# Kernel tuning notes

Measured on AMD Instinct MI355X. Metric: run time of the kernel, lower is better.

Reference implementation:

```python
import math
import jax
import jax.numpy as jnp
from jax import lax


D_MODEL = 1024
BATCH = 8
SEQ = 4096
DEPTH = 2

GRID_W = 64
CTX_LEN = 256
HEAD_DIM = 64
ATTN_W = D_MODEL // 2
N_Q_HEADS = ATTN_W // HEAD_DIM
N_KV_HEADS = max(1, N_Q_HEADS // 4)
GQA_GROUP = N_Q_HEADS // N_KV_HEADS
KV_W = N_KV_HEADS * HEAD_DIM
ROPE_AXIS_DIM = HEAD_DIM // 2
ROPE_THETA = 10000.0
Q_BLOCK = 128
FOURIER_W = D_MODEL // 4
FOURIER_GROUPS = 4
FOURIER_GROUP_DIM = FOURIER_W // FOURIER_GROUPS
HYENA_W = D_MODEL - ATTN_W - FOURIER_W
HYENA_BANDS = 16
HYENA_EMB = 1 + 2 * HYENA_BANDS
HYENA_FILTER_W = 64
HYENA_FAST_DECAY = 0.3
HYENA_SLOW_DECAY = 1.5
HYENA_TARGET = 1e-2
MIX_W = ATTN_W + FOURIER_W + HYENA_W
Q0 = 0
K0 = ATTN_W
V0 = K0 + KV_W
F0 = V0 + KV_W
H0 = F0 + FOURIER_W
IN_W = H0 + 3 * HYENA_W
D_FF = int(math.ceil(8 * D_MODEL / 3 / 128)) * 128
NORM_EPS = 1e-6


def rmsnorm(x, g):
    xf = x.astype(jnp.float32)
    y = xf * lax.rsqrt(jnp.mean(xf * xf, axis=-1, keepdims=True) + NORM_EPS)
    return (y * g.astype(jnp.float32)).astype(x.dtype)


def dwconv3(u, w, b):
    up = jnp.pad(u, ((0, 0), (1, 1), (0, 0)))
    return up[:, :-2] * w[0] + up[:, 1:-1] * w[1] + up[:, 2:] * w[2] + b


def rope2d(x, ang_r, ang_c):
    def rot(xa, ang):
        cos = jnp.cos(ang)[:, None, :].astype(xa.dtype)
        sin = jnp.sin(ang)[:, None, :].astype(xa.dtype)
        x1, x2 = jnp.split(xa, 2, axis=-1)
        return jnp.concatenate([x1 * cos - x2 * sin, x2 * cos + x1 * sin], axis=-1)
    xr, xc = jnp.split(x, 2, axis=-1)
    return jnp.concatenate([rot(xr, ang_r), rot(xc, ang_c)], axis=-1)


def attend(q, k, v):
    s = jnp.einsum('bqhgd,bkhd->bhgqk', q, k).astype(jnp.float32) * (HEAD_DIM ** -0.5)
    p = jax.nn.softmax(s, axis=-1).astype(v.dtype)
    return jnp.einsum('bhgqk,bkhd->bqhgd', p, v)


def blocked_attention(q, k, v):
    B, L = q.shape[0], q.shape[1]
    nb = L // Q_BLOCK
    qb = q.reshape(B, nb, Q_BLOCK, N_KV_HEADS, GQA_GROUP, HEAD_DIM).swapaxes(0, 1)
    ob = lax.map(lambda qq: attend(qq, k, v), qb)
    return ob.swapaxes(0, 1).reshape(B, L, ATTN_W)


def fourier_mix(f, w):
    B, L, _ = f.shape
    fg = f.astype(jnp.float32).reshape(B, L, FOURIER_GROUPS, FOURIER_GROUP_DIM)
    y = jnp.fft.fft2(fg, axes=(1, 3), norm='ortho').real.astype(f.dtype)
    return y.reshape(B, L, FOURIER_W) @ w


def hyena_filter(L, w1, b1, fr1, w2, b2, fr2, w3):
    f32 = jnp.float32
    t = jnp.linspace(0.0, 1.0, L, dtype=f32)[:, None]
    bands = jnp.linspace(1e-4, HYENA_BANDS - 1, HYENA_BANDS, dtype=f32)
    ang = (2.0 * math.pi) * jnp.arange(L, dtype=f32)[:, None] / L * bands[None, :]
    z = jnp.concatenate([t, jnp.cos(ang), -jnp.sin(ang)], axis=-1)
    h = jnp.sin(fr1.astype(f32) * (z @ w1.astype(f32) + b1.astype(f32)))
    h = jnp.sin(fr2.astype(f32) * (h @ w2.astype(f32) + b2.astype(f32)))
    h = h @ w3.astype(f32)
    deltas = jnp.abs(jnp.linspace(math.log(HYENA_TARGET) / HYENA_SLOW_DECAY,
                                  math.log(HYENA_TARGET) / HYENA_FAST_DECAY, HYENA_W, dtype=f32))
    decay = jnp.exp(-t * deltas[None, :])
    h_fwd = h[:, :HYENA_W] * decay
    h_bwd = h[:, HYENA_W:] * decay
    two = jnp.concatenate([h_fwd, jnp.zeros((1, HYENA_W), f32), h_bwd[:0:-1]], axis=0)
    return two / jnp.sum(jnp.abs(two), axis=0, keepdims=True)


def hyena_longconv(u, filt, bias):
    L = u.shape[1]
    n = 2 * L
    uf = jnp.fft.rfft(u.astype(jnp.float32), n=n, axis=1)
    kf = jnp.fft.rfft(filt, n=n, axis=0)
    y = jnp.fft.irfft(uf * kf[None], n=n, axis=1)[:, :L]
    return (y + u.astype(jnp.float32) * bias.astype(jnp.float32)).astype(u.dtype)


def hyena_mix(p, conv_w, conv_b, filt, bias):
    uc = dwconv3(p, conv_w, conv_b)
    x0, x1, v = jnp.split(uc, 3, axis=-1)
    return x0 * hyena_longconv(x1 * v, filt, bias)


def conv_ffn(h, w_up, w_c, b_c, w_down):
    u = dwconv3(h @ w_up, w_c, b_c)
    gate, val = jnp.split(u, 2, axis=-1)
    return (jax.nn.silu(gate) * val) @ w_down


def setup_inputs(seed: int = 0) -> dict:
    key = jax.random.key(seed)
    ks = jax.random.split(key, 32)
    f32 = jnp.float32

    def nrm(k, shape, scale):
        return jax.random.normal(k, shape, f32) * scale

    def gain(k, shape):
        return 1.0 + 0.05 * jax.random.normal(k, shape, f32)

    return {
        'x': nrm(ks[0], (BATCH, SEQ, D_MODEL), 1.0),
        'c': nrm(ks[1], (BATCH, D_MODEL), 1.0),
        'ctx': nrm(ks[2], (BATCH, CTX_LEN, D_MODEL), 1.0),
        'c_ctx': nrm(ks[3], (D_MODEL,), 1.0),
        'w_mod': nrm(ks[4], (DEPTH, D_MODEL, 6 * D_MODEL), 0.5 * D_MODEL ** -0.5),
        'b_mod': nrm(ks[5], (DEPTH, 6 * D_MODEL), 0.02),
        'g_pre_mix': gain(ks[6], (DEPTH, D_MODEL)),
        'g_post_mix': gain(ks[7], (DEPTH, D_MODEL)),
        'g_pre_ffn': gain(ks[8], (DEPTH, D_MODEL)),
        'g_post_ffn': gain(ks[9], (DEPTH, D_MODEL)),
        'w_in': nrm(ks[10], (DEPTH, D_MODEL, IN_W), D_MODEL ** -0.5),
        'g_q': gain(ks[11], (DEPTH, HEAD_DIM)),
        'g_k': gain(ks[12], (DEPTH, HEAD_DIM)),
        'w_fourier': nrm(ks[13], (DEPTH, FOURIER_W, FOURIER_W), FOURIER_W ** -0.5),
        'w_hy_conv': nrm(ks[14], (DEPTH, 3, 3 * HYENA_W), 3 ** -0.5),
        'b_hy_conv': nrm(ks[15], (DEPTH, 3 * HYENA_W), 0.02),
        'hy_w1': nrm(ks[16], (DEPTH, HYENA_EMB, HYENA_FILTER_W), HYENA_EMB ** -0.5),
        'hy_b1': nrm(ks[17], (DEPTH, HYENA_FILTER_W), 0.1),
        'hy_fr1': gain(ks[18], (DEPTH, HYENA_FILTER_W)),
        'hy_w2': nrm(ks[19], (DEPTH, HYENA_FILTER_W, HYENA_FILTER_W), HYENA_FILTER_W ** -0.5),
        'hy_b2': nrm(ks[20], (DEPTH, HYENA_FILTER_W), 0.1),
        'hy_fr2': gain(ks[21], (DEPTH, HYENA_FILTER_W)),
        'hy_w3': nrm(ks[22], (DEPTH, HYENA_FILTER_W, 2 * HYENA_W), HYENA_FILTER_W ** -0.5),
        'hy_bias': nrm(ks[23], (DEPTH, HYENA_W), 0.1),
        'w_out': nrm(ks[24], (DEPTH, MIX_W, D_MODEL), MIX_W ** -0.5),
        'w_up': nrm(ks[25], (DEPTH, D_MODEL, 2 * D_FF), D_MODEL ** -0.5),
        'w_ffn_conv': nrm(ks[26], (DEPTH, 3, 2 * D_FF), 3 ** -0.5),
        'b_ffn_conv': nrm(ks[27], (DEPTH, 2 * D_FF), 0.02),
        'w_down': nrm(ks[28], (DEPTH, D_FF, D_MODEL), D_FF ** -0.5),
    }


def reference(x, c, ctx, c_ctx, w_mod, b_mod, g_pre_mix, g_post_mix, g_pre_ffn, g_post_ffn,
              w_in, g_q, g_k, w_fourier, w_hy_conv, b_hy_conv, hy_w1, hy_b1, hy_fr1,
              hy_w2, hy_b2, hy_fr2, hy_w3, hy_bias, w_out, w_up, w_ffn_conv, b_ffn_conv, w_down):
    B, L, _ = x.shape
    C = ctx.shape[1]
    ROWS = L // GRID_W
    row = jnp.repeat(jnp.arange(ROWS, dtype=jnp.float32), GRID_W)
    col = jnp.tile(jnp.arange(GRID_W, dtype=jnp.float32), ROWS)
    inv = ROPE_THETA ** (-jnp.arange(0, ROPE_AXIS_DIM, 2, dtype=jnp.float32) / ROPE_AXIS_DIM)
    ang_r = row[:, None] * inv[None, :]
    ang_c = col[:, None] * inv[None, :]

    for i in range(DEPTH):
        last = i == DEPTH - 1
        mod_x = (jax.nn.silu(c) @ w_mod[i] + b_mod[i])[:, None, :]
        mod_c = (jax.nn.silu(c_ctx) @ w_mod[i] + b_mod[i])[None, None, :]
        sh1, sc1, ga1, sh2, sc2, ga2 = jnp.split(mod_x, 6, axis=-1)
        csh1, csc1, cga1, csh2, csc2, cga2 = jnp.split(mod_c, 6, axis=-1)
        hy_params = (hy_w1[i], hy_b1[i], hy_fr1[i], hy_w2[i], hy_b2[i], hy_fr2[i], hy_w3[i])

        hx = rmsnorm(x, g_pre_mix[i]) * (1.0 + sc1) + sh1
        hc = rmsnorm(ctx, g_pre_mix[i]) * (1.0 + csc1) + csh1
        px = hx @ w_in[i]
        pc = hc @ (w_in[i][:, K0:F0] if last else w_in[i])
        pc_kv = pc if last else pc[..., K0:F0]

        kc = rmsnorm(pc_kv[..., :KV_W].reshape(B, C, N_KV_HEADS, HEAD_DIM), g_k[i])
        vc = pc_kv[..., KV_W:].reshape(B, C, N_KV_HEADS, HEAD_DIM)
        q = rope2d(rmsnorm(px[..., Q0:K0].reshape(B, L, N_Q_HEADS, HEAD_DIM), g_q[i]), ang_r, ang_c)
        k = rope2d(rmsnorm(px[..., K0:V0].reshape(B, L, N_KV_HEADS, HEAD_DIM), g_k[i]), ang_r, ang_c)
        v = px[..., V0:F0].reshape(B, L, N_KV_HEADS, HEAD_DIM)
        k_all = jnp.concatenate([kc, k], axis=1)
        v_all = jnp.concatenate([vc, v], axis=1)
        attn_x = blocked_attention(q.reshape(B, L, N_KV_HEADS, GQA_GROUP, HEAD_DIM), k_all, v_all)
        four_x = fourier_mix(px[..., F0:H0], w_fourier[i])
        hy_x = hyena_mix(px[..., H0:], w_hy_conv[i], b_hy_conv[i], hyena_filter(L, *hy_params), hy_bias[i])
        mix_x = jnp.concatenate([attn_x, four_x, hy_x], axis=-1) @ w_out[i]
        x = x + ga1 * rmsnorm(mix_x, g_post_mix[i])

        if not last:
            qc = rmsnorm(pc[..., Q0:K0].reshape(B, C, N_Q_HEADS, HEAD_DIM), g_q[i])
            attn_c = attend(qc.reshape(B, C, N_KV_HEADS, GQA_GROUP, HEAD_DIM), kc, vc).reshape(B, C, ATTN_W)
            four_c = fourier_mix(pc[..., F0:H0], w_fourier[i])
            hy_c = hyena_mix(pc[..., H0:], w_hy_conv[i], b_hy_conv[i], hyena_filter(C, *hy_params), hy_bias[i])
            mix_c = jnp.concatenate([attn_c, four_c, hy_c], axis=-1) @ w_out[i]
            ctx = ctx + cga1 * rmsnorm(mix_c, g_post_mix[i])

        fx = rmsnorm(x, g_pre_ffn[i]) * (1.0 + sc2) + sh2
        yx = conv_ffn(fx, w_up[i], w_ffn_conv[i], b_ffn_conv[i], w_down[i])
        x = x + ga2 * rmsnorm(yx, g_post_ffn[i])
        if not last:
            fc = rmsnorm(ctx, g_pre_ffn[i]) * (1.0 + csc2) + csh2
            yc = conv_ffn(fc, w_up[i], w_ffn_conv[i], b_ffn_conv[i], w_down[i])
            ctx = ctx + cga2 * rmsnorm(yc, g_post_ffn[i])

    return x
```

## Files before the change

### kernel.hip

```cpp
#define MK_REP 0
#include <hip/hip_runtime.h>
#include <hip/hip_cooperative_groups.h>
#include <hip/hip_bf16.h>
#include <cstdio>
#include <cstdint>
#include <cmath>
namespace cg = cooperative_groups;
__device__ __forceinline__ int mk_tid() { int t = threadIdx.x; asm volatile("" : "+v"(t)); return t; }
namespace pg8 {
#define PG8_LAS __attribute__((address_space(3)))
typedef unsigned short bf16_t;
typedef short bf16x8 __attribute__((ext_vector_type(8)));
typedef float f32x4 __attribute__((ext_vector_type(4)));
typedef unsigned u32x4 __attribute__((ext_vector_type(4)));
constexpr int BM = 256, BK = 64, HALF = 128, HTB = HALF * BK * 2  , STAGE_BYTES = 8 * HTB, NXCD = 8, WGM = 8;

__host__ __device__ __forceinline__ int lds_byte(int r, int c) { const int st = (r >> 4) * 2 + (c >> 5), rr = r & 15, cc = c & 31, ob = rr * 64 + cc * 2; return st * 1024 + (ob ^ (((ob >> 9) & 1) << 5)); }
__host__ __device__ __forceinline__ void stage_rc(int b, int& R, int& C) { const int st = b / 1024, sb = b % 1024, swz = sb ^ (((sb >> 9) & 1) << 5); R = (st >> 1) * 16 + swz / 64; C = (st & 1) * 32 + (swz % 64) / 2; }
__host__ __device__ __forceinline__ int perm32(int rho) { const int n = rho >> 4, i = rho & 15; return 8 * (i >> 2) + 4 * n + (i & 3); }

struct Unit { int pm, pn; };
struct Gemm { const bf16_t* A; const bf16_t* Bt; int M, N, K; };

struct StaticOrder {
// ... 322 lines not shown
    for(int i=0;i<4;++i){const int row=i*8+(lane>>3),ch=lane&7; const u32x4 v=*(const u32x4*)(stg+row*64+ch*8); *(u32x4*)(Ow+(long)row*OPITCH+ch*8)=v;} }
  asm volatile("s_waitcnt lgkmcnt(0)\n\ts_barrier":::"memory");
  #undef DMA_K
  #undef DMA_V
  #undef CMASK
  #undef START
  #undef RESC
  #undef ROT
}
#undef SBAR
#undef WAIT_BAR
}

namespace mk {
using pg8::bf16_t; using pg8::f32x4; using pg8::Unit; using pg8::cvt_pk_bf16;
#define LAS __attribute__((address_space(3)))
typedef unsigned u32x2 __attribute__((ext_vector_type(2)));
typedef unsigned u32x4 __attribute__((ext_vector_type(4)));
typedef float f32x2 __attribute__((ext_vector_type(2)));
typedef short bf16x8 __attribute__((ext_vector_type(8)));
typedef float f32x16 __attribute__((ext_vector_type(16)));

constexpr int DM = 1024, NB = 8, SL = 4096, CL = 256, ML = NB * SL, MC = NB * CL, MT = ML + MC;
constexpr int INW = 1792, DFF = 2816, UPW = 5632, MIXK = 1280, KVP = 128, QP = 512, KVB = SL + CL;
constexpr int HALF_A = 16384;
constexpr float EPS = 1e-6f;
constexpr float QSCALE = 0.125f * 1.4426950408889634f;

constexpr size_t MiB = 1u << 20;
constexpr size_t WS_CTL = 0;
constexpr size_t WS_MODP = 1 * MiB;
constexpr size_t WS_MOD = 5 * MiB;
constexpr size_t WS_T = 6 * MiB;
constexpr size_t WS_TW = 7 * MiB;
constexpr size_t WS_W = 8 * MiB;
constexpr size_t W_LAYER = 24 * MiB;
constexpr size_t WS_ADFT = 56 * MiB;
constexpr size_t WS_ADFTC = 88 * MiB;
constexpr size_t WS_KF = 89 * MiB;
constexpr size_t WS_KFC = 121 * MiB;
constexpr size_t WS_CX = 122 * MiB;
constexpr size_t WS_XN = 130 * MiB;
constexpr size_t WS_TMP = 198 * MiB;
constexpr size_t WS_Q = WS_TMP;
constexpr size_t WS_K = WS_TMP + 34 * MiB;
constexpr size_t WS_V = WS_TMP + 43 * MiB;
constexpr size_t WS_FT = WS_TMP + 52 * MiB;
constexpr size_t WS_FTC = WS_TMP + 68 * MiB;
constexpr size_t WS_PT = WS_TMP + 69 * MiB;
constexpr size_t WS_PTC = WS_TMP + 117 * MiB;
constexpr size_t WS_MIX = WS_TMP + 120 * MiB;
constexpr size_t WS_HRAW = WS_TMP + 206 * MiB;
constexpr size_t WS_U = WS_TMP;
constexpr size_t WS_G = WS_TMP + 198 * MiB;
constexpr size_t WS_END = WS_TMP + 297 * MiB;

struct Params { const float* in[29]; float* out; unsigned char* ws; int ph_lo, ph_hi; };
enum { I_X = 0, I_C, I_CTX, I_CCTX, I_WMOD, I_BMOD, I_GPREMIX, I_GPOSTMIX, I_GPREFFN, I_GPOSTFFN, I_WIN, I_GQ, I_GK, I_WF, I_WHC, I_BHC,
       I_HW1, I_HB1, I_HFR1, I_HW2, I_HB2, I_HFR2, I_HW3, I_HBIAS, I_WOUT, I_WUP, I_WFC, I_BFC, I_WDOWN };

__device__ __forceinline__ unsigned f2bf(float f) { unsigned u = __builtin_bit_cast(unsigned, f); return (u + 0x7fffu + ((u >> 16) & 1u)) >> 16; }
__device__ __forceinline__ unsigned pk2(float lo, float hi) { return f2bf(lo) | (f2bf(hi) << 16); }
__device__ __forceinline__ float bflo(unsigned w) { return __uint_as_float(w << 16); }
__device__ __forceinline__ float bfhi(unsigned w) { return __uint_as_float(w & 0xffff0000u); }
__device__ __forceinline__ float bf2f(bf16_t h) { return __uint_as_float((unsigned)h << 16); }
__device__ __forceinline__ float wave_sum(float v) {
#pragma unroll
    for (int o = 1; o < 64; o <<= 1) v += __shfl_xor(v, o);
    return v;
}

struct EpiPlain {
    static constexpr bool PERM = true, AFTER_DRAIN = false;
    bf16_t* O; int ldc;
    __device__ __forceinline__ void operator()(const f32x4 (&acc)[2][2][4][2], const Unit& u, int wr, int wc, int fr, int fq) const {
        const int row0 = u.pm * 256 + wr * 64 + fr; const int col0 = u.pn * 256 + wc * 32 + 8 * fq;
#pragma unroll
        for (int ai = 0; ai < 2; ++ai)
#pragma unroll
            for (int m = 0; m < 4; ++m) { bf16_t* rowp = O + (size_t)(row0 + ai * 128 + m * 16) * ldc + col0;
#pragma unroll
                for (int bj = 0; bj < 2; ++bj) { const f32x4 v0 = acc[ai][bj][m][0], v1 = acc[ai][bj][m][1];
                    u32x4 w; w.x = cvt_pk_bf16(v0[0], v0[1]); w.y = cvt_pk_bf16(v0[2], v0[3]); w.z = cvt_pk_bf16(v1[0], v1[1]); w.w = cvt_pk_bf16(v1[2], v1[3]);
                    *(u32x4*)(rowp + bj * 128) = w; } }
    }
};

struct EpiFourier {
    static constexpr bool PERM = true, AFTER_DRAIN = false;
    bf16_t* MIXp; int Lh; int rowbase0; int rowstride;
    __device__ __forceinline__ void operator()(const f32x4 (&acc)[2][2][4][2], const Unit& u, int wr, int wc, int fr, int fq) const {
        asm volatile("" : "+v"(fr), "+v"(fq), "+s"(wr), "+s"(wc));
        const int b = u.pn; const int len = 2 * Lh; const int rb = rowbase0 + b * rowstride;
#pragma unroll
        for (int ai = 0; ai < 2; ++ai)
#pragma unroll
            for (int m = 0; m < 4; ++m) {
                const int r = u.pm * 256 + ai * 128 + wr * 64 + m * 16 + fr;
                const bool isS = r > Lh; const int k = isS ? r - Lh : r;
                const bool edge = (k == 0) || (k == Lh);
#pragma unroll
                for (int bj = 0; bj < 2; ++bj) { const f32x4 v0 = acc[ai][bj][m][0], v1 = acc[ai][bj][m][1];
                    const int ch = bj * 128 + wc * 32 + 8 * fq;
                    u32x4 w; w.x = cvt_pk_bf16(v0[0], v0[1]); w.y = cvt_pk_bf16(v0[2], v0[3]); w.z = cvt_pk_bf16(v1[0], v1[1]); w.w = cvt_pk_bf16(v1[2], v1[3]);
                    const int col = 512 + (isS ? 256 : 0) + ch;
                    *(u32x4*)(MIXp + (size_t)(rb + k) * MIXK + col) = w;
                    if (!edge) { u32x4 wm = w; if (isS) { wm.x ^= 0x80008000u; wm.y ^= 0x80008000u; wm.z ^= 0x80008000u; wm.w ^= 0x80008000u; }
// ... 43 lines not shown
                    f32x4 cs = (f32x4){1.f, 1.f, 1.f, 1.f}, sn = (f32x4){0.f, 0.f, 0.f, 0.f};
                    if (!isctx) { cs = *(const f32x4*)(rope + p * 16 + 4 * fq); sn = *(const f32x4*)(rope + 1024 + p * 16 + 4 * fq); }
                    const size_t qrow = (size_t)pm * 256 + rl;
                    const size_t kvrow = isctx ? (size_t)b * KVB + rl : (size_t)b * KVB + CL + t;
#pragma unroll
                    for (int bj = 0; bj < 2; ++bj) {
                        if (pn == 2 && bj == 1) {
#pragma unroll
                            for (int n = 0; n < 2; ++n) { const f32x4 x = acc[ai][bj][m][n]; u32x2 w; w.x = cvt_pk_bf16(x[0], x[1]); w.y = cvt_pk_bf16(x[2], x[3]);
                                *(u32x2*)(V + kvrow * KVP + wc * 32 + 16 * n + 4 * fq) = w; }
                        } else {
                            const float ssq = xch[(rl * 2 + bj) * 4 + wc] + xch[(rl * 2 + bj) * 4 + (wc ^ 1)];
                            const float rstd = rsqrtf(ssq * (1.0f / 64.0f) + EPS) * osc;
                            const f32x4 y1 = acc[ai][bj][m][0] * rstd * g1, y2 = acc[ai][bj][m][1] * rstd * g2;
                            const f32x4 o1 = y1 * cs - y2 * sn, o2 = y2 * cs + y1 * sn;
                            u32x2 w1, w2; w1.x = cvt_pk_bf16(o1[0], o1[1]); w1.y = cvt_pk_bf16(o1[2], o1[3]); w2.x = cvt_pk_bf16(o2[0], o2[1]); w2.y = cvt_pk_bf16(o2[2], o2[3]);
                            bf16_t* dst = (pn == 2) ? (K + kvrow * KVP + wc * 32 + 4 * fq) : (Q + qrow * QP + pn * 256 + bj * 128 + wc * 32 + 4 * fq);
                            *(u32x2*)dst = w1; *(u32x2*)(dst + 16) = w2;
                        }
                    }
                    asm volatile("" ::: "memory"); __builtin_amdgcn_sched_barrier(0);
                }
        }
#ifndef T_NOTR
        else {
            const int NC = (pn == 3) ? 256 : 768; const int cb = (pn == 3) ? 0 : (pn - 4) * 256;
            bf16_t* base; int tl;
            if (isctx) { base = ((pn == 3) ? fTc : PTc) + (size_t)b * NC * CL; tl = CL; }
            else { base = ((pn == 3) ? fT : PT) + (size_t)b * NC * SL + tbase; tl = SL; }
            const int lane = fq * 16 + fr;
            LAS bf16_t* stg = (LAS bf16_t*)((LAS unsigned char*)xch + 8192) + (wr * 4 + wc) * 1152;
#pragma unroll
            for (int ai = 0; ai < 2; ++ai)
#pragma unroll
                for (int bj = 0; bj < 2; ++bj)
#pragma unroll
                    for (int n = 0; n < 2; ++n) {
#pragma unroll
                        for (int m = 0; m < 4; ++m) { const f32x4 x = acc[ai][bj][m][n];
#pragma unroll
                            for (int j = 0; j < 4; ++j) stg[(4 * fq + j) * 72 + m * 16 + fr] = (bf16_t)f2bf(x[j]); }
                        asm volatile("s_waitcnt lgkmcnt(0)" ::: "memory");
                        bf16_t* dst = base + (size_t)(cb + bj * 128 + wc * 32 + 16 * n) * tl + ai * 128 + wr * 64;
#pragma unroll
                        for (int i = 0; i < 2; ++i) { const int v = lane + 64 * i, col = v >> 3, k = v & 7;
                            const u32x4 w = *(const LAS u32x4*)(stg + col * 72 + k * 8);
                            *(u32x4*)(dst + (size_t)col * tl + 8 * k) = w; }
                        asm volatile("s_waitcnt lgkmcnt(0)" ::: "memory");
                    }
        }
#endif
    }
};

struct OneUnit { int pm, pn;
    __device__ __forceinline__ bool next(int i, Unit& u) const { if (i > 0) return false; u.pm = pm; u.pn = pn; return true; }
    __device__ __forceinline__ void a_ready(const Unit&) const {}
    __device__ __forceinline__ void done(const Unit&) const {}
};

constexpr int AT_K = 0, AT_V = 16384, AT_WS = 32768, AT_OST = 32768 + 2048;
__device__ __forceinline__ void attn_unit(const bf16_t* Qu, const bf16_t* Kh, const bf16_t* Vh, bf16_t* Ou, int NT, char* shm) {
    using namespace attn_body;
    const int tid = mk_tid(), lane = tid & 63, r32 = lane & 31, hi = lane >> 5; const int wid = __builtin_amdgcn_readfirstlane(tid >> 6);
    const unsigned lds0 = (unsigned)(uintptr_t)shm;
    float* wsf = (float*)(shm + AT_WS) + wid * 64;
    const bf16_t* ksrc = Kh + (size_t)lane * KVP + wid * 8;
    const bf16_t* vsrc = Vh + (size_t)(16 * (wid & 3) + (lane >> 2)) * KVP + (wid >> 2) * 32 + (lane & 3) * 8;
    const unsigned kdst = lds0 + AT_K + wid * 1024, vdst = lds0 + AT_V + wid * 1024;
#define DMA_K(t, slot) glds16(ksrc + (size_t)(t) * 64 * KVP, (unsigned)__builtin_amdgcn_readfirstlane(kdst + (slot)))
#define DMA_V(t, slot) glds16(vsrc + (size_t)(t) * 64 * KVP, (unsigned)__builtin_amdgcn_readfirstlane(vdst + (slot)))
    const int vb0 = (int)(lds0 + AT_V) + ((lane >> 4) & 1) * 32 + (lane & 3) * 8 + (4 * hi + ((lane & 15) >> 2)) * 64;
    DMA_K(0, 0); DMA_V(0, 0);
    const bf16_t* Qw = Qu + (size_t)(wid * 32) * QP;
    bf16x8 qr[4];
#pragma unroll
    for (int d0 = 0; d0 < 4; ++d0) qr[d0] = *reinterpret_cast<const bf16x8*>(&Qw[(size_t)r32 * QP + d0 * 16 + hi * 8]);
    float mrun = -INFINITY, l_reg = 0.f; f32x16 o[2]; o[0] = f32x16{}; o[1] = f32x16{};
    f32x16 zero16 = f32x16{};
    for (int t = 0; t < NT; ++t) {
        const int buf = (t & 1) * 8192;
        if (t + 1 < NT) { DMA_K(t + 1, buf ^ 8192); DMA_V(t + 1, buf ^ 8192); asm volatile("s_waitcnt vmcnt(2)\n\ts_barrier" ::: "memory"); }
        else { asm volatile("s_waitcnt vmcnt(0)\n\ts_barrier" ::: "memory"); }
        f32x16 p0, p1;
        qkt(p0, p1, shm + AT_K + buf, qr, zero16, r32, hi);
        float rm = p0[0];
#pragma unroll
        for (int r = 1; r < 16; ++r) rm = fmaxf(rm, p0[r]);
#pragma unroll
        for (int r = 0; r < 16; ++r) rm = fmaxf(rm, p1[r]);
        rm = fmaxf(rm, __shfl_xor(rm, 32));
        const float mnew = fmaxf(mrun, rm);
        const float f = __builtin_amdgcn_exp2f(mrun - mnew);
        mrun = mnew;
        float sacc = 0.f;
#pragma unroll
        for (int r = 0; r < 16; ++r) { p0[r] = __builtin_amdgcn_exp2f(p0[r] - mnew); p1[r] = __builtin_amdgcn_exp2f(p1[r] - mnew); sacc += p0[r] + p1[r]; }
        l_reg = l_reg * f + sacc;
        if (hi == 0) wsf[r32] = f;
        asm volatile("s_waitcnt lgkmcnt(0)" ::: "memory");
#pragma unroll
        for (int r = 0; r < 16; ++r) { const float fr_ = wsf[crow(r, hi)]; o[0][r] *= fr_; o[1][r] *= fr_; }
        u32x4 pw0, pw1, pw2, pw3;
        pw0 = (u32x4){cvtpk_s(p0[0], p0[1]), cvtpk_s(p0[2], p0[3]), cvtpk_s(p0[4], p0[5]), cvtpk_s(p0[6], p0[7])};
        pw1 = (u32x4){cvtpk_s(p0[8], p0[9]), cvtpk_s(p0[10], p0[11]), cvtpk_s(p0[12], p0[13]), cvtpk_s(p0[14], p0[15])};
        pw2 = (u32x4){cvtpk_s(p1[0], p1[1]), cvtpk_s(p1[2], p1[3]), cvtpk_s(p1[4], p1[5]), cvtpk_s(p1[6], p1[7])};
// ... 166 lines not shown
                s += (y[j].x * y[j].x + y[j].y * y[j].y) + (y[j].z * y[j].z + y[j].w * y[j].w); }
            const float rstd = rsqrtf(wave_sum(s) * (1.0f / DM) + EPS);
            float* xo = isctx ? xc_out + (size_t)(row - ML) * DM : xl_out + (size_t)row * DM;
#pragma unroll
            for (int j = 0; j < 4; ++j) { const f32x4 g = *(const f32x4*)(gpost + 4 * lane + 256 * j); const f32x4 ga = *(const f32x4*)(modA + (size_t)mb * 6144 + ga_off + 4 * lane + 256 * j);
                v[j] = v[j] + ga * (y[j] * rstd * g); *(f32x4*)(xo + 4 * lane + 256 * j) = v[j]; }
        }
        if (XN) {
            float s = 0.f;
#pragma unroll
            for (int j = 0; j < 4; ++j) s += (v[j].x * v[j].x + v[j].y * v[j].y) + (v[j].z * v[j].z + v[j].w * v[j].w);
            const float rstd = rsqrtf(wave_sum(s) * (1.0f / DM) + EPS);
#pragma unroll
            for (int j = 0; j < 4; ++j) { const f32x4 g = *(const f32x4*)(gpre + 4 * lane + 256 * j); const f32x4 sc = *(const f32x4*)(modB + (size_t)mb * 6144 + sc_off + 4 * lane + 256 * j);
                const f32x4 sh = *(const f32x4*)(modB + (size_t)mb * 6144 + sh_off + 4 * lane + 256 * j);
                const f32x4 o = (v[j] * rstd * g) * (1.0f + sc) + sh; u32x2 w; w.x = pk2(o.x, o.y); w.y = pk2(o.z, o.w);
                *(u32x2*)(XN + (size_t)row * DM + 4 * lane + 256 * j) = w; }
        }
    }
}

__device__ __forceinline__ void glu_pass(int blk, int nblk, int tid, int r0, int nrows, const bf16_t* U, bf16_t* G, const float* wc, const float* bc) {
    const int nitems = nrows / 8;
    for (int it = blk; it < nitems; it += nblk) {
        for (int p = tid; p < 8 * 352; p += 512) {
            const int rl = it * 8 + p / 352, vc = p % 352, j0 = vc * 8; const int r = r0 + rl;
            int t, len; if (r >= ML) { t = (r - ML) & (CL - 1); len = CL; } else { t = r & (SL - 1); len = SL; }
            const bool hm = t > 0, hp = t < len - 1;
            const bf16_t* ur = U + (size_t)rl * UPW + j0;
            const u32x4 z4 = (u32x4){0u, 0u, 0u, 0u};
            const u32x4 g0 = *(const u32x4*)ur, gm = hm ? *(const u32x4*)(ur - UPW) : z4, gp = hp ? *(const u32x4*)(ur + UPW) : z4;
            const u32x4 v0 = *(const u32x4*)(ur + DFF), vm = hm ? *(const u32x4*)(ur + DFF - UPW) : z4, vp = hp ? *(const u32x4*)(ur + DFF + UPW) : z4;
            unsigned outw[4];
#pragma unroll
            for (int q = 0; q < 4; ++q) {
                float res[2];
#pragma unroll
                for (int h = 0; h < 2; ++h) {
                    const int j = j0 + 2 * q + h;
                    const float a_m = h ? bfhi(gm[q]) : bflo(gm[q]), a_0 = h ? bfhi(g0[q]) : bflo(g0[q]), a_p = h ? bfhi(gp[q]) : bflo(gp[q]);
                    const float c_m = h ? bfhi(vm[q]) : bflo(vm[q]), c_0 = h ? bfhi(v0[q]) : bflo(v0[q]), c_p = h ? bfhi(vp[q]) : bflo(vp[q]);
                    const float cg = a_m * wc[j] + a_0 * wc[UPW + j] + a_p * wc[2 * UPW + j] + bc[j];
                    const float cv = c_m * wc[DFF + j] + c_0 * wc[UPW + DFF + j] + c_p * wc[2 * UPW + DFF + j] + bc[DFF + j];
                    const float sg = cg / (1.0f + __expf(-cg));
                    res[h] = sg * cv;
                }
                outw[q] = pk2(res[0], res[1]);
            }
            *(u32x4*)(G + (size_t)rl * DFF + j0) = (u32x4){outw[0], outw[1], outw[2], outw[3]};
        }
    }
}

__device__ __forceinline__ void transpose_item(const float* W, int ldw, bf16_t* WT, int ldt, int nblk, int item, LAS float* scr, int lane) {
    const int kb = item / nblk, nb = item % nblk, k0 = 64 * kb, n0 = 32 * nb;
#pragma unroll 8
    for (int i = 0; i < 32; ++i) { const int kk = 2 * i + (lane >> 5); scr[kk * 33 + (lane & 31)] = W[(size_t)(k0 + kk) * ldw + n0 + (lane & 31)]; }
    asm volatile("s_waitcnt lgkmcnt(0)" ::: "memory");
    const int c = lane & 7;
#pragma unroll
    for (int j = 0; j < 4; ++j) { const int n = (lane >> 3) + 8 * j; const LAS float* s = scr + (8 * c) * 33 + n;
        u32x4 o; o.x = pk2(s[0 * 33], s[1 * 33]); o.y = pk2(s[2 * 33], s[3 * 33]); o.z = pk2(s[4 * 33], s[5 * 33]); o.w = pk2(s[6 * 33], s[7 * 33]);
        *(u32x4*)(WT + (size_t)(n0 + n) * ldt + k0 + 8 * c) = o; }
    asm volatile("s_waitcnt lgkmcnt(0)" ::: "memory");
}
}

using namespace mk;
typedef const __attribute__((address_space(4))) Params* KP;
__device__ __forceinline__ KP kp_get() { KP p = (KP)__builtin_amdgcn_kernarg_segment_ptr(); asm volatile("" : "+s"(p)); return p; }
#ifndef MK_REP
#define MK_REP 0
#endif
#define REP(k) for (int rep_ = 0; rep_ < 1 + ((MK_REP >> (k)) & 1); ++rep_)
#ifndef MK_EN
#define MK_EN 0xffff
#endif
#define EN(k) if constexpr ((MK_EN >> (k)) & 1)
constexpr int LDS_BYTES = 159744;
constexpr int XCH_OFF = 131072;
constexpr int MISC_OFF = 131072 + 8192 + 18432;

#define RLX_AGENT __ATOMIC_RELAXED, __HIP_MEMORY_SCOPE_AGENT
#define XB_TMO      128
#define XB_XCNT(j)  (256  + 64 * (j))
#define XB_XSUB(j)  (1280 + 64 * (j))
#define XB_XGEN(j)  (2304 + 64 * (j))
#define XB_TOP      3328
#define XB_TOPGEN   3392
#define XCD_BAR_WORDS 3456
#define XB_SPIN_CAP (1u << 18)

__device__ __forceinline__ unsigned xb_ld(unsigned* p)              { return __hip_atomic_load(p, __ATOMIC_RELAXED, __HIP_MEMORY_SCOPE_AGENT); }
__device__ __forceinline__ unsigned xb_add(unsigned* p, unsigned v) { return __hip_atomic_fetch_add(p, v, __ATOMIC_RELAXED, __HIP_MEMORY_SCOPE_AGENT); }
__device__ __forceinline__ unsigned xb_xcc_id() { return (unsigned)__builtin_amdgcn_s_getreg((3 << 11) | 20) & 0xFu; }
#define XB_SPIN(cond, bar) do { unsigned _sp = 0; while (cond) { __builtin_amdgcn_s_sleep(1); \
    if ((++_sp & 255u) == 0u) { if (xb_ld(&(bar)[XB_TMO])) break; if (_sp > XB_SPIN_CAP) { atomicAdd(&(bar)[XB_TMO], 1u); break; } } } } while (0)

struct XcdBarrier {
    unsigned* bar; unsigned x;
    volatile LAS unsigned* st;
};

__device__ __forceinline__ XcdBarrier xcd_barrier_post(unsigned* bar, volatile LAS unsigned* st) {
    XcdBarrier b; b.bar = bar; b.x = xb_xcc_id(); b.st = st;
    if (threadIdx.x == 0) (void)xb_add(&bar[XB_XCNT(b.x)], 1u);
    return b;
}
__device__ __forceinline__ void xcd_barrier_complete(unsigned* bar, unsigned x, unsigned& nloc, unsigned& nx) {
    const unsigned G = gridDim.x * gridDim.y * gridDim.z;
    unsigned sum, cnt, mine, sp = 0u;
    for (;;) {
        sum = 0u; cnt = 0u; mine = 0u;
#pragma unroll
        for (unsigned j = 0; j < 16; ++j) { const unsigned c = xb_ld(&bar[XB_XCNT(j)]); sum += c; cnt += (c > 0u) ? 1u : 0u; mine = (j == x) ? c : mine; }
        if (sum == G) break;
        __builtin_amdgcn_s_sleep(1);
        if ((++sp & 255u) == 0u) { if (xb_ld(&bar[XB_TMO])) break; if (sp > XB_SPIN_CAP) { atomicAdd(&bar[XB_TMO], 1u); break; } }
    }
    nloc = mine > 0u ? mine : 1u; nx = cnt > 0u ? cnt : 1u;
}

__device__ __forceinline__ void xcd_barrier(const XcdBarrier& b) {
    asm volatile("s_waitcnt vmcnt(0)" ::: "memory");
    __syncthreads();
    if (threadIdx.x == 0) {
        unsigned* bar = b.bar;
        __builtin_amdgcn_s_waitcnt(0);
        unsigned nloc = b.st[0], nx = b.st[1];
        if (nloc == 0u) { xcd_barrier_complete(bar, b.x, nloc, nx); b.st[0] = nloc; b.st[1] = nx; }
        const unsigned old = xb_add(&bar[XB_XSUB(b.x)], 1u);
        const unsigned gen = old / nloc;
        if (old + 1u == (gen + 1u) * nloc) {
            __builtin_amdgcn_fence(__ATOMIC_RELEASE, "agent");
            asm volatile("s_waitcnt vmcnt(0)" ::: "memory");
            const unsigned og = xb_add(&bar[XB_TOP], 1u);
            const unsigned tg = og / nx;
            if (og + 1u == (tg + 1u) * nx) xb_add(&bar[XB_TOPGEN], 1u);
            else XB_SPIN(xb_ld(&bar[XB_TOPGEN]) == tg, bar);
            __builtin_amdgcn_fence(__ATOMIC_ACQUIRE, "agent");
            xb_add(&bar[XB_XGEN(b.x)], 1u);
            asm volatile("s_waitcnt vmcnt(0)" ::: "memory");
        } else {
            XB_SPIN(xb_ld(&bar[XB_XGEN(b.x)]) == gen, bar);
            __builtin_amdgcn_fence(__ATOMIC_ACQUIRE, "agent");
            asm volatile("s_waitcnt vmcnt(0)" ::: "memory");
        }
    }
    __syncthreads();
}

__device__ __forceinline__ bf16_t* wlayer(unsigned char* ws, int l, size_t off) { return (bf16_t*)(ws + WS_W + (size_t)l * W_LAYER + off); }
constexpr size_t OFF_WIN = 0, OFF_WOUT = 4 * MiB, OFF_WUP = 7 * MiB, OFF_WDOWN = 18 * MiB;

__device__ __forceinline__ void setup0(KP pp, LAS unsigned char* lds, int tid, int lane, int wave) {
    unsigned char* ws = pp->ws;
    {
        LAS float* scr = (LAS float*)(lds + wave * 16384);
        const int gw = blockIdx.x * 8 + wave, NGW = gridDim.x * 8;
        constexpr int I_IN = 16 * 56, I_UP = 16 * 176, I_DN = 44 * 32, I_OA = 8 * 32, I_OH = 4 * 32, I_L = I_IN + I_UP + I_DN + I_OA + I_OH;
        for (int it = gw; it < 2 * I_L; it += NGW) {
            const int l = it / I_L; int r = it % I_L;
            if (r < I_IN) { transpose_item(pp->in[I_WIN] + (size_t)l * DM * INW, INW, wlayer(ws, l, OFF_WIN), DM, 56, r, scr, lane); continue; } r -= I_IN;
            if (r < I_UP) { transpose_item(pp->in[I_WUP] + (size_t)l * DM * UPW, UPW, wlayer(ws, l, OFF_WUP), DM, 176, r, scr, lane); continue; } r -= I_UP;
            if (r < I_DN) { transpose_item(pp->in[I_WDOWN] + (size_t)l * DFF * DM, DM, wlayer(ws, l, OFF_WDOWN), DFF, 32, r, scr, lane); continue; } r -= I_DN;
            if (r < I_OA) { transpose_item(pp->in[I_WOUT] + (size_t)l * DM * DM, DM, wlayer(ws, l, OFF_WOUT), MIXK, 32, r, scr, lane); continue; } r -= I_OA;
            transpose_item(pp->in[I_WOUT] + (size_t)l * DM * DM + (size_t)768 * DM, DM, wlayer(ws, l, OFF_WOUT) + 1024, MIXK, 32, r, scr, lane);
        }
    }
    __syncthreads();
    constexpr int N_MOD = 192, N_MLP = 512 + 32 + 512, N_DFT = 4096 + 256, N_T = 1024, N_TAB = 1;
    constexpr int NIT = N_MOD + N_MLP + N_DFT + N_T + N_TAB;
    LAS float* fl = (LAS float*)lds;
    for (int it = blockIdx.x; it < NIT; it += gridDim.x) {
        int r = it;
        if (r < N_MOD) {
            const int l = r / 96, cb = (r % 96) / 8, kc = r % 8;
            for (int idx = tid; idx < 9 * 128; idx += 512) { const int rr = idx / 128, k = idx % 128; const float cv = rr < 8 ? pp->in[I_C][rr * DM + kc * 128 + k] : pp->in[I_CCTX][kc * 128 + k];
                fl[idx] = cv / (1.0f + __expf(-cv)); }
            __syncthreads();
            const int j = cb * 512 + tid; float acc[9];
#pragma unroll
            for (int rr = 0; rr < 9; ++rr) acc[rr] = 0.f;
            const float* wm = pp->in[I_WMOD] + (size_t)l * DM * 6144 + (size_t)(kc * 128) * 6144 + j;
            for (int k = 0; k < 128; ++k) { const float w = wm[(size_t)k * 6144];
#pragma unroll
                for (int rr = 0; rr < 9; ++rr) acc[rr] += fl[rr * 128 + k] * w; }
            float* mp = (float*)(ws + WS_MODP) + ((size_t)(l * 8 + kc) * 9) * 6144 + j;
#pragma unroll
            for (int rr = 0; rr < 9; ++rr) mp[(size_t)rr * 6144] = acc[rr];
            __syncthreads();
            continue;
        }
        r -= N_MOD;
        if (r < N_MLP) {
            int l, which, t0;
            if (r < 512) { l = 0; which = 0; t0 = r * 8; } else if (r < 544) { l = 0; which = 1; t0 = (r - 512) * 8; } else { l = 1; which = 0; t0 = (r - 544) * 8; }
            const int T = which ? CL : SL;
            LAS float* Z = fl; LAS float* H1 = fl + 8 * 36; LAS float* H2 = H1 + 512;
            if (tid < 128) { const int p = tid >> 4, i = tid & 15; const int t = t0 + p; const float band = 1e-4f + (float)i * ((15.0f - 1e-4f) / 15.0f);
                const float ang = ((6.2831855f * (float)t) / (float)T) * band; Z[p * 36 + 1 + i] = cosf(ang); Z[p * 36 + 17 + i] = -sinf(ang);
                if (i == 0) Z[p * 36] = (float)t / (float)(T - 1); }
            __syncthreads();
            { const int p = tid >> 6, j = tid & 63; const float* w1 = pp->in[I_HW1] + (size_t)l * 33 * 64; float s = pp->in[I_HB1][l * 64 + j];
              for (int i = 0; i < 33; ++i) s += Z[p * 36 + i] * w1[i * 64 + j];
              H1[p * 64 + j] = sinf(pp->in[I_HFR1][l * 64 + j] * s); }
            __syncthreads();
            { const int p = tid >> 6, j = tid & 63; const float* w2 = pp->in[I_HW2] + (size_t)l * 64 * 64; float s = pp->in[I_HB2][l * 64 + j];
              for (int i = 0; i < 64; ++i) s += H1[p * 64 + i] * w2[i * 64 + j];
              H2[p * 64 + j] = sinf(pp->in[I_HFR2][l * 64 + j] * s); }
            __syncthreads();
            { const int j = tid; const float* w3 = pp->in[I_HW3] + (size_t)l * 64 * 512 + j; float acc[8];
#pragma unroll
              for (int p = 0; p < 8; ++p) acc[p] = 0.f;
              for (int i = 0; i < 64; ++i) { const float w = w3[(size_t)i * 512];
#pragma unroll
                  for (int p = 0; p < 8; ++p) acc[p] += H2[p * 64 + i] * w; }
// ... 79 lines not shown

    REP(6) { PH_BEGIN EN(0) setup0(pp, lds, tid, lane, wave); PH_END --ph; } ++ph;
    REP(6) { PH_BEGIN EN(1) setup1(pp, lds, tid); PH_END --ph; } ++ph;
    PH_BEGIN EN(2) norm_rows(gw, NGW, lane, MT, pp->in[I_X], pp->in[I_CTX], nullptr, nullptr, nullptr, nullptr, nullptr, 0, XN, pp->in[I_GPREMIX], MOD, 1024, 0); PH_END

    for (int l = 0; l < 2; ++l) {
        const bool last = (l == 1);
        const int MR = last ? ML : MT;
        PH_BEGIN {
            pg8::Gemm g{XN, wlayer(ws, l, OFF_WIN), MT, INW, DM}; pg8::StaticOrder S; S.init(MT, INW, G, (int)blockIdx.x);
            EpiInProj E{Qb, Kb, Vb, fT, fTc, PT, PTc, pp->in[I_GQ] + l * 64, pp->in[I_GK] + l * 64, rope, (LAS float*)(lds + XCH_OFF)};
            REP(0) EN(3) pg8::gemm_phase<EpiInProj, pg8::StaticOrder, true, true>(lds, g, S, E);
        } PH_END
        PH_BEGIN {
            const int nF = last ? 128 : 136, nA = last ? 1024 : 1088, nH1 = last ? 1024 : 2048, nH = nH1 * (1 + ((MK_REP >> 7) & 1));
            for (;;) {
                KP pq = kp_get(); unsigned char* wq = pq->ws; const int tq = mk_tid();
                if (tq == 0) misc[0] = (int)atomicAdd((unsigned*)(wq + WS_CTL) + 64 * (1 + l), 1u);
                __syncthreads();
                int it = misc[0];
                __syncthreads();
                if (it >= nF + nA + nH) break;
                bf16_t* MIXq = (bf16_t*)(wq + WS_MIX);
                if (it < nF) {
                    if (it < 128) { pg8::Gemm g{(const bf16_t*)(wq + WS_ADFT), (const bf16_t*)(wq + WS_FT), 4096, 2048, 4096}; OneUnit S{it >> 3, it & 7}; EpiFourier E{MIXq, 2048, 0, SL};
                        REP(3) EN(4) pg8::gemm_phase<EpiFourier, OneUnit, false, true>(lds, g, S, E); }
                    else { pg8::Gemm g{(const bf16_t*)(wq + WS_ADFTC), (const bf16_t*)(wq + WS_FTC), 256, 2048, 256}; OneUnit S{0, it - 128}; EpiFourier E{MIXq, 128, ML, CL};
                        REP(3) EN(4) pg8::gemm_phase<EpiFourier, OneUnit, false, true>(lds, g, S, E); }
                    continue;
                }
                it -= nF;
                if (it < nA) {
                    const bf16_t* Qq = (const bf16_t*)(wq + WS_Q); const bf16_t* Kq = (const bf16_t*)(wq + WS_K); const bf16_t* Vq = (const bf16_t*)(wq + WS_V);
                    int b, h, NT; size_t qrow;
                    if (it < 1024) { b = it >> 7; h = (it >> 4) & 7; qrow = (size_t)b * SL + (it & 15) * 256; NT = KVB / 64; }
                    else { const int r = it - 1024; b = r >> 3; h = r & 7; qrow = (size_t)ML + b * CL; NT = CL / 64; }
                    const size_t kv0 = (size_t)b * KVB;
                    REP(1) EN(5) attn_body::attn_unit2<8>((const attn_body::bf16*)(Qq + qrow * QP + h * 64), (const attn_body::bf16*)(Kq + kv0 * KVP + (h >> 2) * 64), (const attn_body::bf16*)(Vq + kv0 * KVP + (h >> 2) * 64), (attn_body::bf16*)(MIXq + qrow * MIXK + h * 64), NT, (char*)lds_raw);
                    continue;
                }
                it -= nA; if (it >= nH1) it -= nH1;
                const float* wc = pq->in[I_WHC] + (size_t)l * 3 * 768; const float* bc = pq->in[I_BHC] + (size_t)l * 768; const float* hb = pq->in[I_HBIAS] + (size_t)l * 256;
                REP(2) EN(6) { if (it < 1024) hyena_job<13>(lds, (const bf16_t*)(wq + WS_PT), (const f32x2*)(wq + WS_TW), (const f32x2*)(wq + WS_KF) + (size_t)l * 256 * 8192, wc, bc, hb, MIXq, 0, it >> 8, it & 255, tq);
                else { const int r = it - 1024; hyena_job<9>(lds, (const bf16_t*)(wq + WS_PTC), (const f32x2*)(wq + WS_TW + 65536), (const f32x2*)(wq + WS_KFC), wc, bc, hb, MIXq, ML, r >> 8, r & 255, tq); } }
            }
        } PH_END
        PH_BEGIN {
            pg8::Gemm g{MIXb, wlayer(ws, l, OFF_WOUT), MR, DM, MIXK}; pg8::StaticOrder S; S.init(MR, DM, G, (int)blockIdx.x);
            EpiPlain E{XN, DM};
            REP(5) EN(7) pg8::gemm_phase<EpiPlain, pg8::StaticOrder, true, true>(lds, g, S, E);
        } PH_END
        PH_BEGIN EN(2) norm_rows(gw, NGW, lane, MR, l == 0 ? pp->in[I_X] : pp->out, l == 0 ? pp->in[I_CTX] : CX, pp->out, CX, XN, pp->in[I_GPOSTMIX] + l * DM, (MOD + (size_t)l * 9 * 6144), 2048,
                           XN, pp->in[I_GPREFFN] + l * DM, (MOD + (size_t)l * 9 * 6144), 4096, 3072); PH_END
        for (int hf = 0; hf < 2; ++hf) {
            const int r0 = hf ? HALF_A : 0, nr = hf ? (MR - HALF_A) : HALF_A;
            PH_BEGIN {
                pg8::Gemm g{XN + (size_t)r0 * DM, wlayer(ws, l, OFF_WUP), nr, UPW, DM}; pg8::StaticOrder S; S.init(nr, UPW, G, (int)blockIdx.x);
                EpiPlain E{Ub, UPW};
                REP(4) EN(8) pg8::gemm_phase<EpiPlain, pg8::StaticOrder, true, true>(lds, g, S, E);
            } PH_END
            PH_BEGIN REP(4) EN(9) glu_pass((int)blockIdx.x, G, tid, r0, nr, Ub, Gb, pp->in[I_WFC] + (size_t)l * 3 * UPW, pp->in[I_BFC] + (size_t)l * UPW); PH_END
            PH_BEGIN {
                pg8::Gemm g{Gb, wlayer(ws, l, OFF_WDOWN), nr, DM, DFF}; pg8::StaticOrder S; S.init(nr, DM, G, (int)blockIdx.x);
                EpiPlain E{XN + (size_t)r0 * DM, DM};
                REP(4) EN(10) pg8::gemm_phase<EpiPlain, pg8::StaticOrder, true, true>(lds, g, S, E);
            } PH_END
        }
        PH_BEGIN EN(2) norm_rows(gw, NGW, lane, MR, pp->out, CX, pp->out, CX, XN, pp->in[I_GPOSTFFN] + l * DM, (MOD + (size_t)l * 9 * 6144), 5120,
                           last ? nullptr : XN, pp->in[I_GPREMIX] + (last ? 0 : (l + 1) * DM), MOD + (size_t)(last ? 0 : (l + 1)) * 9 * 6144, 1024, 0); PH_END
    }
}

constexpr int N_PHASES = 3 + 2 * 11;
#ifndef MK_MULTI
#define MK_MULTI 0
#endif
extern "C" void kernel_launch(void* const* d_in, const int* in_sizes, int n_in, void* d_out, int out_size, void* d_ws, size_t ws_size, hipStream_t stream) {
    static int grid = 0;
    if (grid == 0) {
        if (n_in != 29 || ws_size < WS_END) { fprintf(stderr, "kernel_launch: bad args n_in %d ws %zu (need %zu)\n", n_in, ws_size, (size_t)WS_END); grid = -1; return; }
        int dev = 0, cus = 0, per_cu = 0;
        hipGetDevice(&dev); hipDeviceGetAttribute(&cus, hipDeviceAttributeMultiprocessorCount, dev);
        if (hipFuncSetAttribute((const void*)mega_fwd, hipFuncAttributeMaxDynamicSharedMemorySize, LDS_BYTES) != hipSuccess) { fprintf(stderr, "hipFuncSetAttribute failed\n"); grid = -1; return; }
        if (hipOccupancyMaxActiveBlocksPerMultiprocessor(&per_cu, (const void*)mega_fwd, 512, LDS_BYTES) != hipSuccess || per_cu < 1) { fprintf(stderr, "occupancy query: %d\n", per_cu); per_cu = 1; }
        (void)hipGetLastError();
        grid = cus * 1;
    }
    if (grid < 0) return;
    hipMemsetAsync((char*)d_ws + WS_CTL, 0, 1 * MiB, stream);
    Params p{};
    for (int i = 0; i < 29; ++i) p.in[i] = (const float*)d_in[i];
    p.out = (float*)d_out; p.ws = (unsigned char*)d_ws;
#if MK_MULTI
    for (int k = 0; k < N_PHASES; ++k) { p.ph_lo = k; p.ph_hi = k + 1; hipLaunchKernelGGL(mega_fwd, dim3(grid), dim3(512), LDS_BYTES, stream, p); }
#else
    p.ph_lo = 0; p.ph_hi = N_PHASES;
    void* args[] = {&p};
    hipError_t e = hipLaunchCooperativeKernel((const void*)mega_fwd, dim3(grid), dim3(512), args, LDS_BYTES, stream);
    if (e != hipSuccess) fprintf(stderr, "cooperative launch failed: %s (grid %d)\n", hipGetErrorString(e), grid);
#endif
}
```

Measured before the change: 4.225 ms.

## Fuse FFN depthwise conv and SiLU-GLU into up-projection GEMM epilogue

The W_up weight is transposed with interleaved gate/value columns, so each 256-wide GEMM tile holds matching gate and value channels. The epilogue then applies the 3-tap row conv and SiLU gating in registers, using DPP lane shifts and an LDS exchange for neighbouring rows, and writes G directly. Rows at the tile boundaries are saved raw and recomputed in a small fixup phase. This removes the round trip of U through memory and the separate GLU pass, and merges the two row halves into single phases, which cuts the phase count. In exchange the epilogue is more complex and adds an extra barrier inside the GEMM.

```diff
diff --git a/kernel.hip b/kernel.hip
--- a/kernel.hip
+++ b/kernel.hip
@@ -398,7 +398,8 @@
 constexpr size_t WS_MIX = WS_TMP + 120 * MiB;
 constexpr size_t WS_HRAW = WS_TMP + 206 * MiB;
 constexpr size_t WS_U = WS_TMP;
-constexpr size_t WS_G = WS_TMP + 198 * MiB;
+constexpr size_t WS_G = WS_TMP;
+constexpr size_t WS_SB = WS_TMP + 190 * MiB;
 constexpr size_t WS_END = WS_TMP + 297 * MiB;
 
 struct Params { const float* in[29]; float* out; unsigned char* ws; int ph_lo, ph_hi; };
@@ -548,6 +549,96 @@
 #endif
     }
 };
+
+
+__device__ __forceinline__ float dppf(float old, float src, int ctrl_sel) {
+    const int o = __builtin_bit_cast(int, old), s = __builtin_bit_cast(int, src); int r;
+    if (ctrl_sel == 0) r = __builtin_amdgcn_update_dpp(o, s, 0x111, 0xf, 0xf, false);
+    else if (ctrl_sel == 1) r = __builtin_amdgcn_update_dpp(o, s, 0x101, 0xf, 0xf, false);
+    else if (ctrl_sel == 2) r = __builtin_amdgcn_update_dpp(o, s, 0x121, 0xf, 0xf, false);
+    else r = __builtin_amdgcn_update_dpp(o, s, 0x12F, 0xf, 0xf, false);
+    return __builtin_bit_cast(float, r);
+}
+__device__ __forceinline__ float silu_mul(float cg, float cv) { return cg * cv * __builtin_amdgcn_rcpf(1.0f + __builtin_amdgcn_exp2f(-1.4426950408889634f * cg)); }
+
+struct EpiGlu {
+    static constexpr bool PERM = true, AFTER_DRAIN = false;
+    bf16_t* G; bf16_t* SB; const float* wcv; const float* bcv; LAS float* xb;
+    __device__ __forceinline__ void operator()(const f32x4 (&acc)[2][2][4][2], const Unit& u, int wr, int wc, int fr, int fq) const {
+        asm volatile("" : "+v"(fr), "+v"(fq), "+s"(wr), "+s"(wc));
+        const int c0 = 128 * u.pn + 32 * wc + 8 * fq;
+#pragma unroll
+        for (int ai = 0; ai < 2; ++ai) {
+            if (fr == 0 || fr == 15) {
+                const int which = fr == 0 ? 0 : 1; LAS float* dst = xb + ((((ai * 2 + wr) * 2 + which) * 4 + wc) * 4 + fq) * 16;
+#pragma unroll
+                for (int bj = 0; bj < 2; ++bj)
+#pragma unroll
+                    for (int n = 0; n < 2; ++n) { const f32x4 x = fr == 0 ? acc[ai][bj][0][n] : acc[ai][bj][3][n]; *(LAS f32x4*)(dst + bj * 8 + n * 4) = x; }
+            }
+        }
+        asm volatile("s_waitcnt lgkmcnt(0)\n\ts_barrier" ::: "memory");
+#pragma unroll
+        for (int n = 0; n < 2; ++n) {
+            f32x4 wg[3], wv[3], bg, bv;
+#pragma unroll
+            for (int d = 0; d < 3; ++d) { wg[d] = *(const f32x4*)(wcv + d * UPW + c0 + 4 * n); wv[d] = *(const f32x4*)(wcv + d * UPW + DFF + c0 + 4 * n); }
+            bg = *(const f32x4*)(bcv + c0 + 4 * n); bv = *(const f32x4*)(bcv + DFF + c0 + 4 * n);
+#pragma unroll
+            for (int ai = 0; ai < 2; ++ai) {
+                int pblk = -1, nblk = -1;
+                if (wr == 1) pblk = ai * 2 + 0; else if (ai == 1) pblk = 0 * 2 + 1;
+                if (wr == 0) nblk = ai * 2 + 1; else if (ai == 0) nblk = 1 * 2 + 0;
+#pragma unroll
+                for (int m = 0; m < 4; ++m) {
+                    f32x4 pg = (f32x4){0.f, 0.f, 0.f, 0.f}, pv = pg, ng = pg, nv = pg;
+                    if (m == 0 && pblk >= 0) { const LAS float* s = xb + (((pblk * 2 + 1) * 4 + wc) * 4 + fq) * 16; pg = *(const LAS f32x4*)(s + n * 4); pv = *(const LAS f32x4*)(s + 8 + n * 4); }
+                    if (m == 3 && nblk >= 0) { const LAS float* s = xb + (((nblk * 2 + 0) * 4 + wc) * 4 + fq) * 16; ng = *(const LAS f32x4*)(s + n * 4); nv = *(const LAS f32x4*)(s + 8 + n * 4); }
+                    float res[4];
+#pragma unroll
+                    for (int j = 0; j < 4; ++j) {
+                        const float cg = acc[ai][0][m][n][j], cv = acc[ai][1][m][n][j];
+                        const float og = m > 0 ? dppf(0.f, acc[ai][0][m - 1][n][j], 2) : pg[j], ov = m > 0 ? dppf(0.f, acc[ai][1][m - 1][n][j], 2) : pv[j];
+                        const float qg = m < 3 ? dppf(0.f, acc[ai][0][m + 1][n][j], 3) : ng[j], qv = m < 3 ? dppf(0.f, acc[ai][1][m + 1][n][j], 3) : nv[j];
+                        const float prg = dppf(og, cg, 0), prv = dppf(ov, cv, 0), nxg = dppf(qg, cg, 1), nxv = dppf(qv, cv, 1);
+                        const float sg = prg * wg[0][j] + cg * wg[1][j] + nxg * wg[2][j] + bg[j];
+                        const float sv = prv * wv[0][j] + cv * wv[1][j] + nxv * wv[2][j] + bv[j];
+                        res[j] = silu_mul(sg, sv);
+                    }
+                    const int rl = ai * 128 + wr * 64 + m * 16 + fr;
+                    u32x2 w; w.x = cvt_pk_bf16(res[0], res[1]); w.y = cvt_pk_bf16(res[2], res[3]);
+                    *(u32x2*)(G + (size_t)(u.pm * 256 + rl) * DFF + c0 + 4 * n) = w;
+                    if (rl < 2 || rl >= 254) {
+                        const int which = rl < 2 ? rl : rl - 252; bf16_t* sb = SB + ((size_t)u.pm * 4 + which) * UPW + c0 + 4 * n;
+                        const f32x4 g0 = acc[ai][0][m][n], v0 = acc[ai][1][m][n];
+                        u32x2 a; a.x = cvt_pk_bf16(g0[0], g0[1]); a.y = cvt_pk_bf16(g0[2], g0[3]);
+                        u32x2 b; b.x = cvt_pk_bf16(v0[0], v0[1]); b.y = cvt_pk_bf16(v0[2], v0[3]);
+                        *(u32x2*)sb = a; *(u32x2*)(sb + DFF) = b;
+                    }
+                }
+            }
+            asm volatile("" ::: "memory");
+        }
+    }
+};
+
+__device__ __forceinline__ void glu_fixup(int blk, int nblk, int tid, int ntiles, const bf16_t* SB, bf16_t* G, const float* wc, const float* bc) {
+    for (int it = blk; it < 2 * ntiles; it += nblk) {
+        const int pm = it >> 1, b = it & 1;
+        const bool isctx = pm >= 128; const bool has_prev = !isctx && (pm & 15) != 0, has_next = !isctx && (pm & 15) != 15;
+        const bf16_t* rp; const bf16_t* rc; const bf16_t* rn; bool hp, hn;
+        if (b == 0) { rp = SB + ((size_t)(pm - 1) * 4 + 3) * UPW; rc = SB + ((size_t)pm * 4 + 0) * UPW; rn = SB + ((size_t)pm * 4 + 1) * UPW; hp = has_prev; hn = true; }
+        else { rp = SB + ((size_t)pm * 4 + 2) * UPW; rc = SB + ((size_t)pm * 4 + 3) * UPW; rn = SB + ((size_t)(pm + 1) * 4 + 0) * UPW; hp = true; hn = has_next; }
+        bf16_t* grow = G + (size_t)(pm * 256 + (b ? 255 : 0)) * DFF;
+        for (int c = tid; c < DFF; c += 512) {
+            const float gp = hp ? bf2f(rp[c]) : 0.f, gc = bf2f(rc[c]), gn = hn ? bf2f(rn[c]) : 0.f;
+            const float vp = hp ? bf2f(rp[DFF + c]) : 0.f, vc = bf2f(rc[DFF + c]), vn = hn ? bf2f(rn[DFF + c]) : 0.f;
+            const float sg = gp * wc[c] + gc * wc[UPW + c] + gn * wc[2 * UPW + c] + bc[c];
+            const float sv = vp * wc[DFF + c] + vc * wc[UPW + DFF + c] + vn * wc[2 * UPW + DFF + c] + bc[DFF + c];
+            grow[c] = (bf16_t)f2bf(silu_mul(sg, sv));
+        }
+    }
+}
 
 struct OneUnit { int pm, pn;
     __device__ __forceinline__ bool next(int i, Unit& u) const { if (i > 0) return false; u.pm = pm; u.pn = pn; return true; }
@@ -820,8 +911,10 @@
     }
 }
 
-__device__ __forceinline__ void transpose_item(const float* W, int ldw, bf16_t* WT, int ldt, int nblk, int item, LAS float* scr, int lane) {
+__device__ __forceinline__ void transpose_item(const float* W, int ldw, bf16_t* WT, int ldt, int nblk, int item, LAS float* scr, int lane, bool remap = false) {
     const int kb = item / nblk, nb = item % nblk, k0 = 64 * kb, n0 = 32 * nb;
+    int n0d = n0;
+    if (remap) { if (n0 < DFF) n0d = 256 * (n0 >> 7) + (n0 & 127); else { const int c = n0 - DFF; n0d = 256 * (c >> 7) + 128 + (c & 127); } }
 #pragma unroll 8
     for (int i = 0; i < 32; ++i) { const int kk = 2 * i + (lane >> 5); scr[kk * 33 + (lane & 31)] = W[(size_t)(k0 + kk) * ldw + n0 + (lane & 31)]; }
     asm volatile("s_waitcnt lgkmcnt(0)" ::: "memory");
@@ -829,7 +922,7 @@
 #pragma unroll
     for (int j = 0; j < 4; ++j) { const int n = (lane >> 3) + 8 * j; const LAS float* s = scr + (8 * c) * 33 + n;
         u32x4 o; o.x = pk2(s[0 * 33], s[1 * 33]); o.y = pk2(s[2 * 33], s[3 * 33]); o.z = pk2(s[4 * 33], s[5 * 33]); o.w = pk2(s[6 * 33], s[7 * 33]);
-        *(u32x4*)(WT + (size_t)(n0 + n) * ldt + k0 + 8 * c) = o; }
+        *(u32x4*)(WT + (size_t)(n0d + n) * ldt + k0 + 8 * c) = o; }
     asm volatile("s_waitcnt lgkmcnt(0)" ::: "memory");
 }
 }
@@ -930,7 +1023,7 @@
         for (int it = gw; it < 2 * I_L; it += NGW) {
             const int l = it / I_L; int r = it % I_L;
             if (r < I_IN) { transpose_item(pp->in[I_WIN] + (size_t)l * DM * INW, INW, wlayer(ws, l, OFF_WIN), DM, 56, r, scr, lane); continue; } r -= I_IN;
-            if (r < I_UP) { transpose_item(pp->in[I_WUP] + (size_t)l * DM * UPW, UPW, wlayer(ws, l, OFF_WUP), DM, 176, r, scr, lane); continue; } r -= I_UP;
+            if (r < I_UP) { transpose_item(pp->in[I_WUP] + (size_t)l * DM * UPW, UPW, wlayer(ws, l, OFF_WUP), DM, 176, r, scr, lane, true); continue; } r -= I_UP;
             if (r < I_DN) { transpose_item(pp->in[I_WDOWN] + (size_t)l * DFF * DM, DM, wlayer(ws, l, OFF_WDOWN), DFF, 32, r, scr, lane); continue; } r -= I_DN;
             if (r < I_OA) { transpose_item(pp->in[I_WOUT] + (size_t)l * DM * DM, DM, wlayer(ws, l, OFF_WOUT), MIXK, 32, r, scr, lane); continue; } r -= I_OA;
             transpose_item(pp->in[I_WOUT] + (size_t)l * DM * DM + (size_t)768 * DM, DM, wlayer(ws, l, OFF_WOUT) + 1024, MIXK, 32, r, scr, lane);
@@ -1116,26 +1209,23 @@
         } PH_END
         PH_BEGIN EN(2) norm_rows(gw, NGW, lane, MR, l == 0 ? pp->in[I_X] : pp->out, l == 0 ? pp->in[I_CTX] : CX, pp->out, CX, XN, pp->in[I_GPOSTMIX] + l * DM, (MOD + (size_t)l * 9 * 6144), 2048,
                            XN, pp->in[I_GPREFFN] + l * DM, (MOD + (size_t)l * 9 * 6144), 4096, 3072); PH_END
-        for (int hf = 0; hf < 2; ++hf) {
-            const int r0 = hf ? HALF_A : 0, nr = hf ? (MR - HALF_A) : HALF_A;
-            PH_BEGIN {
-                pg8::Gemm g{XN + (size_t)r0 * DM, wlayer(ws, l, OFF_WUP), nr, UPW, DM}; pg8::StaticOrder S; S.init(nr, UPW, G, (int)blockIdx.x);
-                EpiPlain E{Ub, UPW};
-                REP(4) EN(8) pg8::gemm_phase<EpiPlain, pg8::StaticOrder, true, true>(lds, g, S, E);
-            } PH_END
-            PH_BEGIN REP(4) EN(9) glu_pass((int)blockIdx.x, G, tid, r0, nr, Ub, Gb, pp->in[I_WFC] + (size_t)l * 3 * UPW, pp->in[I_BFC] + (size_t)l * UPW); PH_END
-            PH_BEGIN {
-                pg8::Gemm g{Gb, wlayer(ws, l, OFF_WDOWN), nr, DM, DFF}; pg8::StaticOrder S; S.init(nr, DM, G, (int)blockIdx.x);
-                EpiPlain E{XN + (size_t)r0 * DM, DM};
-                REP(4) EN(10) pg8::gemm_phase<EpiPlain, pg8::StaticOrder, true, true>(lds, g, S, E);
-            } PH_END
-        }
+        PH_BEGIN {
+            pg8::Gemm g{XN, wlayer(ws, l, OFF_WUP), MR, UPW, DM}; pg8::StaticOrder S; S.init(MR, UPW, G, (int)blockIdx.x);
+            EpiGlu E{Gb, (bf16_t*)(ws + WS_SB), pp->in[I_WFC] + (size_t)l * 3 * UPW, pp->in[I_BFC] + (size_t)l * UPW, (LAS float*)(lds + XCH_OFF)};
+            REP(4) EN(8) pg8::gemm_phase<EpiGlu, pg8::StaticOrder, true, true>(lds, g, S, E);
+        } PH_END
+        PH_BEGIN EN(9) glu_fixup((int)blockIdx.x, G, tid, MR / 256, (const bf16_t*)(ws + WS_SB), Gb, pp->in[I_WFC] + (size_t)l * 3 * UPW, pp->in[I_BFC] + (size_t)l * UPW); PH_END
+        PH_BEGIN {
+            pg8::Gemm g{Gb, wlayer(ws, l, OFF_WDOWN), MR, DM, DFF}; pg8::StaticOrder S; S.init(MR, DM, G, (int)blockIdx.x);
+            EpiPlain E{XN, DM};
+            REP(4) EN(10) pg8::gemm_phase<EpiPlain, pg8::StaticOrder, true, true>(lds, g, S, E);
+        } PH_END
         PH_BEGIN EN(2) norm_rows(gw, NGW, lane, MR, pp->out, CX, pp->out, CX, XN, pp->in[I_GPOSTFFN] + l * DM, (MOD + (size_t)l * 9 * 6144), 5120,
                            last ? nullptr : XN, pp->in[I_GPREMIX] + (last ? 0 : (l + 1) * DM), MOD + (size_t)(last ? 0 : (l + 1)) * 9 * 6144, 1024, 0); PH_END
     }
 }
 
-constexpr int N_PHASES = 3 + 2 * 11;
+constexpr int N_PHASES = 3 + 2 * 8;
 #ifndef MK_MULTI
 #define MK_MULTI 0
 #endif
```

Measured after the change: 3.649 ms. -13.6%, faster.
